# Performance work log

Measured on AMD Instinct MI355X. Metric: run time of the kernel, lower is better.

The kernel has to match this reference:

```python
"""Two-layer YOCO-style hybrid streaming-encoder trunk.

Layer 0 (self part): RMSNorm -> differential attention (two softmax maps per head,
learned lambda, per-head RMS sub-norm) with a shared T5 relative-position bias and a
block-causal chunk mask -> residual; RMSNorm -> squared-ReLU MLP -> residual.
Shared K/V: RMSNorm of the residual stream after the last mixer-A layer (including
its MLP) -> keys, values and per-head forget-gate cumulative log-decay, computed once.
Layer 1 (cross part): RMSNorm -> own query projection -> forgetting attention over the
shared K/V (logit[t,s] += c[t] - c[s], frame-causal s <= t) -> residual; RMSNorm ->
squared-ReLU MLP -> residual. Final RMSNorm.

Input x: (BATCH, SEQ, D_MODEL) float32. Output: (BATCH, SEQ, D_MODEL).
"""
import math
import jax, jax.numpy as jnp
from jax import lax

D_MODEL = 2048
BATCH = 2
SEQ = 16384
DEPTH = 2

CHUNK = 64
Q_BLOCK = 128
N_A_LAYERS = DEPTH // 2
N_B_LAYERS = DEPTH - N_A_LAYERS
HEAD_DIM = 128
DIFF_HEADS = D_MODEL // (2 * HEAD_DIM)
DIFF_VDIM = 2 * HEAD_DIM
FOX_HEADS = D_MODEL // HEAD_DIM
D_FF = 4 * D_MODEL
REL_BUCKETS = 32
REL_MAX_DIST = 128
NORM_EPS = 1e-6
SUBLN_EPS = 1e-5
NEG = -1e30


def rmsnorm(x, g, eps=NORM_EPS):
    xf = x.astype(jnp.float32)
    y = xf * lax.rsqrt(jnp.mean(xf * xf, axis=-1, keepdims=True) + eps)
    return (y * g.astype(jnp.float32)).astype(x.dtype)


def t5_bucket(rel):
    """Bidirectional T5 bucket of rel = key_pos - query_pos (int32)."""
    half = REL_BUCKETS // 2
    max_exact = half // 2
    ret = jnp.where(rel > 0, half, 0)
    n = jnp.abs(rel)
    nf = jnp.maximum(n, 1).astype(jnp.float32)
    large = max_exact + (jnp.log(nf / max_exact) / math.log(REL_MAX_DIST / max_exact)
                         * (half - max_exact)).astype(jnp.int32)
    large = jnp.minimum(large, half - 1)
    return ret + jnp.where(n < max_exact, n, large)


def diff_attention(h, w_qkv, lq1, lk1, lq2, lk2, subln_g, rel_table, lambda_init):
    """Differential attention with T5 bias and block-causal chunk mask.
    h: (B,S,D) normalised input. Returns per-head normalised outputs (B,S,D)."""
    B, S, _ = h.shape
    nb = S // Q_BLOCK
    q, k, v = jnp.split(h @ w_qkv, 3, axis=-1)
    q = q.reshape(B, nb, Q_BLOCK, DIFF_HEADS, 2, HEAD_DIM).transpose(1, 0, 3, 4, 2, 5)
    k = k.reshape(B, S, DIFF_HEADS, 2, HEAD_DIM).transpose(0, 2, 3, 1, 4)
    v = v.reshape(B, S, DIFF_HEADS, DIFF_VDIM).transpose(0, 2, 1, 3)
    f32 = jnp.float32
    lam = (jnp.exp(jnp.sum(lq1.astype(f32) * lk1.astype(f32)))
           - jnp.exp(jnp.sum(lq2.astype(f32) * lk2.astype(f32))) + lambda_init)
    key_pos = jnp.arange(S, dtype=jnp.int32)
    scale = HEAD_DIM ** -0.5

    def block(args):
        qi, bi = args
        q_pos = bi * Q_BLOCK + jnp.arange(Q_BLOCK, dtype=jnp.int32)
        s = jnp.einsum('bhcqd,bhckd->bhcqk', qi, k).astype(f32) * scale
        rel = key_pos[None, :] - q_pos[:, None]
        bias = jnp.transpose(rel_table[t5_bucket(rel)], (2, 0, 1)).astype(f32)
        mask = (key_pos[None, :] // CHUNK) <= (q_pos[:, None] // CHUNK)
        s = jnp.where(mask, s + bias[None, :, None], NEG)
        p = jax.nn.softmax(s, axis=-1)
        a = p[:, :, 0] - lam * p[:, :, 1]
        return jnp.einsum('bhqk,bhkv->bhqv', a.astype(v.dtype), v)

    o = lax.map(block, (q, jnp.arange(nb, dtype=jnp.int32)))
    o = rmsnorm(o, subln_g, SUBLN_EPS) * (1.0 - lambda_init)
    return o.transpose(1, 0, 3, 2, 4).reshape(B, S, D_MODEL)


def shared_kv(h, g, w_k, w_v, w_f, b_f):
    """Shared keys/values/cumulative log-forget from the residual stream."""
    B, S, _ = h.shape
    hn = rmsnorm(h, g)
    k = (hn @ w_k).reshape(B, S, FOX_HEADS, HEAD_DIM).transpose(0, 2, 1, 3)
    v = (hn @ w_v).reshape(B, S, FOX_HEADS, HEAD_DIM).transpose(0, 2, 1, 3)
    log_f = jax.nn.log_sigmoid((hn @ w_f + b_f).astype(jnp.float32))
    c = jnp.cumsum(log_f, axis=1).transpose(0, 2, 1)
    return k, v, c


def forgetting_attention(h, w_q, k, v, c):
    """FoX attention: softmax(q.k/sqrt(d) + c[t] - c[s]) over s <= t."""
    B, S, _ = h.shape
    nb = S // Q_BLOCK
    q = (h @ w_q).reshape(B, nb, Q_BLOCK, FOX_HEADS, HEAD_DIM).transpose(1, 0, 3, 2, 4)
    cq = c.reshape(B, FOX_HEADS, nb, Q_BLOCK).transpose(2, 0, 1, 3)
    key_pos = jnp.arange(S, dtype=jnp.int32)
    scale = HEAD_DIM ** -0.5

    def block(args):
        qi, ci, bi = args
        q_pos = bi * Q_BLOCK + jnp.arange(Q_BLOCK, dtype=jnp.int32)
        s = jnp.einsum('bhqd,bhkd->bhqk', qi, k).astype(jnp.float32) * scale
        mask = key_pos[None, :] <= q_pos[:, None]
        s = jnp.where(mask, s + ci[..., None] - c[:, :, None, :], NEG)
        p = jax.nn.softmax(s, axis=-1)
        return jnp.einsum('bhqk,bhkd->bhqd', p.astype(v.dtype), v)

    o = lax.map(block, (q, cq, jnp.arange(nb, dtype=jnp.int32)))
    return o.transpose(1, 0, 3, 2, 4).reshape(B, S, D_MODEL)


def sq_relu_mlp(h, w_in, w_out):
    return jnp.square(jax.nn.relu(h @ w_in)) @ w_out


def setup_inputs(seed: int = 0) -> dict:
    key = jax.random.key(seed)
    ks = jax.random.split(key, 24)
    D = D_MODEL
    nrm = jax.random.normal
    f32 = jnp.float32
    return {
        "x": nrm(ks[0], (BATCH, SEQ, D), f32),
        "rel_bias_table": 0.5 * nrm(ks[1], (REL_BUCKETS, DIFF_HEADS), f32),
        "attn_norm_g": 1.0 + 0.02 * nrm(ks[2], (DEPTH, D), f32),
        "mlp_norm_g": 1.0 + 0.02 * nrm(ks[3], (DEPTH, D), f32),
        "w_qkv_a": nrm(ks[4], (N_A_LAYERS, D, 3 * D), f32) * D ** -0.5,
        "lam_q1": 0.1 * nrm(ks[5], (N_A_LAYERS, HEAD_DIM), f32),
        "lam_k1": 0.1 * nrm(ks[6], (N_A_LAYERS, HEAD_DIM), f32),
        "lam_q2": 0.1 * nrm(ks[7], (N_A_LAYERS, HEAD_DIM), f32),
        "lam_k2": 0.1 * nrm(ks[8], (N_A_LAYERS, HEAD_DIM), f32),
        "subln_g": 1.0 + 0.02 * nrm(ks[9], (N_A_LAYERS, DIFF_VDIM), f32),
        "w_o_a": nrm(ks[10], (N_A_LAYERS, D, D), f32) * D ** -0.5,
        "kv_norm_g": 1.0 + 0.02 * nrm(ks[11], (D,), f32),
        "w_k_b": nrm(ks[12], (D, D), f32) * D ** -0.5,
        "w_v_b": nrm(ks[13], (D, D), f32) * D ** -0.5,
        "w_f_b": nrm(ks[14], (D, FOX_HEADS), f32) * D ** -0.5,
        "b_f_b": 2.0 + 0.1 * nrm(ks[15], (FOX_HEADS,), f32),
        "w_q_b": nrm(ks[16], (N_B_LAYERS, D, D), f32) * D ** -0.5,
        "w_o_b": nrm(ks[17], (N_B_LAYERS, D, D), f32) * D ** -0.5,
        "w_mlp_in": nrm(ks[18], (DEPTH, D, D_FF), f32) * D ** -0.5,
        "w_mlp_out": nrm(ks[19], (DEPTH, D_FF, D), f32) * D_FF ** -0.5,
        "final_norm_g": 1.0 + 0.02 * nrm(ks[20], (D,), f32),
    }


def reference(x, rel_bias_table, attn_norm_g, mlp_norm_g, w_qkv_a, lam_q1, lam_k1,
              lam_q2, lam_k2, subln_g, w_o_a, kv_norm_g, w_k_b, w_v_b, w_f_b, b_f_b,
              w_q_b, w_o_b, w_mlp_in, w_mlp_out, final_norm_g):
    h = x
    k_sh = v_sh = c_sh = None
    for layer in range(DEPTH):
        hn = rmsnorm(h, attn_norm_g[layer])
        if layer < N_A_LAYERS:
            i = layer
            lambda_init = 0.8 - 0.6 * math.exp(-0.3 * layer)
            o = diff_attention(hn, w_qkv_a[i], lam_q1[i], lam_k1[i], lam_q2[i], lam_k2[i],
                               subln_g[i], rel_bias_table, lambda_init)
            h = h + o @ w_o_a[i]
        else:
            j = layer - N_A_LAYERS
            if j == 0:
                k_sh, v_sh, c_sh = shared_kv(h, kv_norm_g, w_k_b, w_v_b, w_f_b, b_f_b)
            o = forgetting_attention(hn, w_q_b[j], k_sh, v_sh, c_sh)
            h = h + o @ w_o_b[j]
        hn = rmsnorm(h, mlp_norm_g[layer])
        h = h + sq_relu_mlp(hn, w_mlp_in[layer], w_mlp_out[layer])
    return rmsnorm(h, final_norm_g)
```

## Files before the change

kernel.hip:

```cpp
#include <hip/hip_runtime.h>
#include <hip/hip_cooperative_groups.h>
#include <cstdio>
#include <cstdint>
namespace cg = cooperative_groups;
namespace pg8 {
#define PG8_LAS __attribute__((address_space(3)))
typedef unsigned short bf16_t;
typedef short bf16x8 __attribute__((ext_vector_type(8)));
typedef float f32x4 __attribute__((ext_vector_type(4)));
typedef unsigned u32x4 __attribute__((ext_vector_type(4)));
constexpr int BM = 256, BK = 64, HALF = 128, HTB = HALF * BK * 2  , STAGE_BYTES = 8 * HTB, NXCD = 8, WGM = 8;

__host__ __device__ __forceinline__ int lds_byte(int r, int c) { const int st = (r >> 4) * 2 + (c >> 5), rr = r & 15, cc = c & 31, ob = rr * 64 + cc * 2; return st * 1024 + (ob ^ (((ob >> 9) & 1) << 5)); }
__host__ __device__ __forceinline__ void stage_rc(int b, int& R, int& C) { const int st = b / 1024, sb = b % 1024, swz = sb ^ (((sb >> 9) & 1) << 5); R = (st >> 1) * 16 + swz / 64; C = (st & 1) * 32 + (swz % 64) / 2; }
__host__ __device__ __forceinline__ int perm32(int rho) { const int n = rho >> 4, i = rho & 15; return 8 * (i >> 2) + 4 * n + (i & 3); }

struct Unit { int pm, pn; };
struct Gemm { const bf16_t* A; const bf16_t* Bt; int M, N, K; };

struct StaticOrder {
    int nM, nN, nwg, G, c;
    __host__ __device__ void init(int M, int N, int G_, int c_) { nM = M / BM; nN = N / BM; nwg = nM * nN; G = G_; c = c_; }
    __host__ __device__ bool next(int i, Unit& u) const {
        const long L = (long)i * G + c; if (L >= nwg) return false;
        int wgid = (int)L; { const int q = nwg / NXCD, r = nwg % NXCD, xcd = wgid % NXCD, off = wgid / NXCD; wgid = (xcd < r ? xcd * (q + 1) : r * (q + 1) + (xcd - r) * q) + off; }
        const int nig = WGM * nN, gid = wgid / nig, fm = gid * WGM, gsz = (nM - fm) < WGM ? (nM - fm) : WGM;
        u.pm = fm + ((wgid % nig) % gsz); u.pn = (wgid % nig) / gsz; return true;
    }
    __device__ __forceinline__ void a_ready(const Unit&) const {}
    __device__ __forceinline__ void done(const Unit&) const {}
};

__device__ __forceinline__ unsigned cvt_pk_bf16(float lo, float hi) { unsigned r; asm volatile("v_cvt_pk_bf16_f32 %0, %1, %2" : "=v"(r) : "v"(lo), "v"(hi)); return r; }
typedef float f32x2 __attribute__((ext_vector_type(2)));
template <int MODE> struct EpiX {
    static constexpr bool PERM = true, AFTER_DRAIN = false;
    bf16_t* O; int ldc; const float* base; float* out; float* F;
    __device__ __forceinline__ void operator()(const f32x4 (&acc)[2][2][4][2], const Unit& u, int wr, int wc, int fr, int fq) const {
        const int row0 = u.pm * BM + wr * 64 + fr, col0 = u.pn * BM + wc * 32 + 8 * fq;
        const bool ftile = (MODE == 3) && (u.pn * BM >= 6144);
#pragma unroll
        for (int ai = 0; ai < 2; ++ai)
#pragma unroll
            for (int m = 0; m < 4; ++m) { const size_t row = (size_t)(row0 + ai * HALF + m * 16);
#pragma unroll
                for (int bj = 0; bj < 2; ++bj) { f32x4 v0 = acc[ai][bj][m][0], v1 = acc[ai][bj][m][1]; const int col = col0 + bj * HALF;
                    if (MODE == 2) { const float* bp = base + row * ldc + col; float* op = out + row * ldc + col;
                        const f32x4 b0 = *(const f32x4*)bp, b1 = *(const f32x4*)(bp + 4); *(f32x4*)op = b0 + v0; *(f32x4*)(op + 4) = b1 + v1; }
                    else if (ftile) { if (bj == 0 && wc == 0 && fq < 2) { float* fp = F + row * 16 + 8 * fq; *(f32x4*)fp = v0; *(f32x4*)(fp + 4) = v1; } }
                    else { if (MODE == 1) {
#pragma unroll
                            for (int e = 0; e < 4; ++e) { const float a = fmaxf(v0[e], 0.f), b = fmaxf(v1[e], 0.f); v0[e] = a * a; v1[e] = b * b; } }
                        u32x4 w; w.x = cvt_pk_bf16(v0[0], v0[1]); w.y = cvt_pk_bf16(v0[2], v0[3]); w.z = cvt_pk_bf16(v1[0], v1[1]); w.w = cvt_pk_bf16(v1[2], v1[3]);
                        *(u32x4*)(O + row * ldc + col) = w; } }
                if (MODE == 2) asm volatile("" ::: "memory"); }
    }
};
template <class Epi, class Sched, bool ALIGN_EPI = false, bool SP2 = false>
__device__ __forceinline__ void gemm_phase(PG8_LAS unsigned char* lds, const Gemm g, const Sched& S, const Epi& E) {
    int tid = threadIdx.x; asm volatile("" : "+v"(tid));
    const int wid = __builtin_amdgcn_readfirstlane(tid >> 6), lane = tid & 63, wr = wid >> 2, wc = wid & 3, fr = lane & 15, fq = lane >> 4;
    const int K = g.K, nt = K / BK;
    unsigned voffA[2], voffB[2];
#pragma unroll
    for (int i = 0; i < 2; ++i) { int R, C; stage_rc(tid * 16 + i * 8192, R, C); const int Rb = Epi::PERM ? ((R & ~31) + perm32(R & 31)) : R;
        voffA[i] = (unsigned)(R * K + C) * 2u; voffB[i] = (unsigned)(Rb * K + C) * 2u; }
    const size_t kstep = (size_t)(BK * 2);
    const size_t hstep = (size_t)HALF * K * 2;
    const size_t tstep = 2 * hstep;
    const unsigned ldsw = (unsigned)wid * 1024u;
    const int aoff = lds_byte(wr * 64 + fr, fq * 8), boff = lds_byte(wc * 32 + fr, fq * 8);
#define PG8_SA(b, h) (((b) * 2 + (h)) * HTB)
#define PG8_SB(b, h) ((4 + (b) * 2 + (h)) * HTB)
#define PG8_STAGE(bufoff, gbase, voff) do { _Pragma("unroll") for (int _i = 0; _i < 2; ++_i) \
        __builtin_amdgcn_global_load_lds((const unsigned*)((const char*)(gbase) + (voff)[_i]), (PG8_LAS unsigned*)(lds + (bufoff) + ldsw + _i * 8192), 16, 0, 0); } while (0)
#define PG8_LDA(dst, b, h) do { _Pragma("unroll") for (int m = 0; m < 4; ++m) _Pragma("unroll") for (int k = 0; k < 2; ++k) dst[m][k] = *(const PG8_LAS bf16x8*)(lds + PG8_SA(b, h) + aoff + m * 2048 + k * 1024); } while (0)
#define PG8_LDB(dst, b, h) do { _Pragma("unroll") for (int n = 0; n < 2; ++n) _Pragma("unroll") for (int k = 0; k < 2; ++k) dst[n][k] = *(const PG8_LAS bf16x8*)(lds + PG8_SB(b, h) + boff + n * 2048 + k * 1024); } while (0)
#define PG8_MMA(ai, bj, At, Bt) do { __builtin_amdgcn_s_setprio(1); _Pragma("unroll") for (int m = 0; m < 4; ++m) _Pragma("unroll") for (int n = 0; n < 2; ++n) _Pragma("unroll") for (int k = 0; k < 2; ++k) \
        acc[ai][bj][m][n] = __builtin_amdgcn_mfma_f32_16x16x32_bf16(Bt[n][k], At[m][k], acc[ai][bj][m][n], 0, 0, 0); __builtin_amdgcn_s_setprio(0); } while (0)
#define PG8_WAIT_V(n) asm volatile("s_waitcnt vmcnt(" #n ")" ::: "memory")
#define PG8_WAIT_L(n) asm volatile("s_waitcnt lgkmcnt(" #n ")" ::: "memory")
#define PG8_BAR __builtin_amdgcn_s_barrier()
#define PG8_SCHED __builtin_amdgcn_sched_barrier(0)
    Unit cur, nxt; int ui = 0;
    if (!S.next(0, cur)) return;
    f32x4 acc[2][2][4][2];
#pragma unroll
    for (int a = 0; a < 2; ++a)
#pragma unroll
        for (int b = 0; b < 2; ++b)
#pragma unroll
            for (int m = 0; m < 4; ++m)
#pragma unroll
                for (int n = 0; n < 2; ++n) acc[a][b][m][n] = (f32x4){0.f, 0.f, 0.f, 0.f};
    bf16x8 At[4][2], B0[2][2], B1[2][2];
    const char* cA = (const char*)g.A + (size_t)cur.pm * tstep; const char* cB = (const char*)g.Bt + (size_t)cur.pn * tstep;
    S.a_ready(cur);
    if constexpr (SP2) {
        PG8_STAGE(PG8_SB(0, 0), cB, voffB); PG8_STAGE(PG8_SB(0, 1), cB + hstep, voffB); PG8_STAGE(PG8_SA(0, 0), cA, voffA); PG8_STAGE(PG8_SA(0, 1), cA + hstep, voffA);
        if (wr == 1) PG8_BAR;
        PG8_WAIT_V(2); PG8_BAR;
        PG8_STAGE(PG8_SB(1, 0), cB + kstep, voffB); PG8_STAGE(PG8_SA(1, 0), cA + kstep, voffA); PG8_STAGE(PG8_SB(1, 1), cB + hstep + kstep, voffB);
        PG8_WAIT_V(6); PG8_BAR;
    } else {
        PG8_STAGE(PG8_SB(0, 0), cB, voffB); PG8_STAGE(PG8_SA(0, 0), cA, voffA); PG8_STAGE(PG8_SB(0, 1), cB + hstep, voffB); PG8_STAGE(PG8_SA(0, 1), cA + hstep, voffA);
        if (wr == 1) PG8_BAR;
        PG8_WAIT_V(4); PG8_BAR;
// ... 242 lines not shown
    SLOAD_H(nxt, kbn, 0); SBAR();
#pragma unroll
    for (int d0 = 0; d0 < 8; ++d0) S.qr[d0] = LD8((const char*)nxt.Q + qo + d0 * 32);
    SBAR();
    finishSM(pA0, pA1, alA, l_reg, pa0, pa1, pa2, pa3); SBAR();
    pv_tile<0, SK>(o, vb0, pa0, pa1, pa2, pa3, ACT(even ? NT - 2 : NT - 1));
    if (even) { MASKT(pB0, pB1, NT - 1); partialSM(pB0, pB1, m_reg, mnB, alB); __syncthreads(); RESC(alB);
        finishSM(pB0, pB1, alB, l_reg, pa0, pa1, pa2, pa3); SBAR(); pv_tile<1, SK>(o, vb0, pa0, pa1, pa2, pa3, ACT(NT - 1)); }
    SBAR(); SEAM_K0();
    if (hi == 0) li_l[r32] = l_reg; asm volatile("s_waitcnt lgkmcnt(0)" ::: "memory");
    float rli[16];
#pragma unroll
    for (int r = 0; r < 16; ++r) rli[r] = __builtin_amdgcn_rcpf(li_l[crow(r, hi)]);
    char* Ow = (char*)cur.O; const unsigned oo = (unsigned)(((wid * QBLK + 4 * hi) * LDO + r32) * 2);
#pragma unroll
    for (int r = 0; r < 16; ++r) { const unsigned orow = (unsigned)(((r & 3) + 8 * (r >> 2)) * LDO * 2);
#pragma unroll
        for (int d0 = 0; d0 < 4; ++d0) { const float v = o[d0][r] * rli[r];
            const float vn = __shfl_xor(v, 1);
            if ((r32 & 1) == 0) *(unsigned*)(Ow + (oo + orow + d0 * 64)) = cvtpk(v, vn); } }
    __syncthreads();
#undef RESC
#undef KBASE
#undef ACT
#undef MASKT
#undef SEAM_K0
#undef HALF_STEP
}
#undef ROWQ
#undef VMW
#undef VMWN
#undef SLOAD_H
#undef SWRITE_HK
#undef SWRITE_HV
#undef SWRITE_H
#undef LD8
#undef SBAR
#undef KSWZ
#undef KROW
}
#define GAS __attribute__((address_space(1)))
#define LAS __attribute__((address_space(3)))
typedef unsigned short bf16;
typedef unsigned v4u __attribute__((ext_vector_type(4)));
typedef unsigned v2u __attribute__((ext_vector_type(2)));
typedef float f32x4 __attribute__((ext_vector_type(4)));
constexpr int NWAVES = 8;
constexpr int BATCH = 2, SEQ = 16384, DM = 2048, TOK = BATCH * SEQ, FF = 8192, NQKV = 6144, NQKV1 = 6400, FH = 16;
constexpr float NORM_EPS = 1e-6f, SUBLN_EPS = 1e-5f, LAMBDA_INIT = 0.2f;
constexpr size_t MiB = 1u << 20;
constexpr size_t WS_F = 0, WS_CB = 2 * MiB;
constexpr size_t WS_WQKV0 = 4 * MiB, WS_WOA = 28 * MiB, WS_WMI0 = 36 * MiB, WS_WMO0 = 68 * MiB, WS_WQKV1 = 100 * MiB, WS_WOB = 126 * MiB, WS_WMI1 = 134 * MiB, WS_WMO1 = 166 * MiB;
constexpr size_t WS_NRM = 198 * MiB;
constexpr size_t WS_QKV = 200 * MiB;
constexpr size_t WS_OC = 584 * MiB;
constexpr size_t WS_HID = 200 * MiB;
constexpr size_t WS_XN = 840 * MiB;
constexpr size_t WS_END = 968 * MiB;
constexpr int LDS_BYTES = 147456;

__device__ __forceinline__ unsigned char* launder_p(unsigned char* p) { asm volatile("" : "+s"(p)); return p; }
__device__ __forceinline__ unsigned f2bf(float f) { unsigned u = __builtin_bit_cast(unsigned, f); return (u + 0x7fffu + ((u >> 16) & 1u)) >> 16; }
__device__ __forceinline__ unsigned pk2(float lo, float hi) { return f2bf(lo) | (f2bf(hi) << 16); }
__device__ __forceinline__ float bf2f(unsigned short b) { return __builtin_bit_cast(float, (unsigned)b << 16); }
__device__ __forceinline__ float wave_sum(float v) {
#pragma unroll
    for (int o = 1; o < 64; o <<= 1) v += __shfl_xor(v, o);
    return v;
}
__device__ __forceinline__ void transpose_item(const float* W, int K, int N, bf16* WT, int row_off, const float* g, LAS float* scr, int item, int lane) {
    const int nblk = N / 32, kb = item / nblk, nb = item % nblk, k0 = 64 * kb, n0 = 32 * nb;
#pragma unroll 8
    for (int i = 0; i < 32; ++i) { const int kk = 2 * i + (lane >> 5); float v = W[(size_t)(k0 + kk) * N + n0 + (lane & 31)]; if (g) v *= g[k0 + kk]; scr[kk * 33 + (lane & 31)] = v; }
    asm volatile("s_waitcnt lgkmcnt(0)" ::: "memory");
    const int c = lane & 7;
#pragma unroll
    for (int j = 0; j < 4; ++j) { const int n = (lane >> 3) + 8 * j; const LAS float* s = scr + (8 * c) * 33 + n;
        v4u o; o.x = pk2(s[0 * 33], s[1 * 33]); o.y = pk2(s[2 * 33], s[3 * 33]); o.z = pk2(s[4 * 33], s[5 * 33]); o.w = pk2(s[6 * 33], s[7 * 33]);
        *(v4u*)(WT + (size_t)(row_off + n0 + n) * K + k0 + 8 * c) = o; }
    asm volatile("s_waitcnt lgkmcnt(0)" ::: "memory");
}
__device__ __forceinline__ void norm_row_to_bf16(const float* xrow, bf16* orow, int lane) {
    const f32x4* xr = (const f32x4*)xrow + lane;
    f32x4 v[8]; float s = 0.f;
#pragma unroll
    for (int j = 0; j < 8; ++j) { v[j] = xr[64 * j]; s += (v[j].x * v[j].x + v[j].y * v[j].y) + (v[j].z * v[j].z + v[j].w * v[j].w); }
    const float rstd = 1.f / sqrtf(wave_sum(s) * (1.f / DM) + NORM_EPS);
    v2u* o8 = (v2u*)orow + lane;
#pragma unroll
    for (int j = 0; j < 8; ++j) { v2u w; w.x = pk2(v[j].x * rstd, v[j].y * rstd); w.y = pk2(v[j].z * rstd, v[j].w * rstd); o8[64 * j] = w; }
}
__device__ __forceinline__ void norm_phase(const float* src, bf16* dst, int gw, int NGW, int lane) {
    for (int m = gw; m < TOK; m += NGW) norm_row_to_bf16(src + (size_t)m * DM, dst + (size_t)m * DM, lane);
}
__device__ __forceinline__ void final_norm_phase(float* io, const float* g, int gw, int NGW, int lane) {
    for (int m = gw; m < TOK; m += NGW) {
        f32x4* xr = (f32x4*)(io + (size_t)m * DM) + lane; const f32x4* gr = (const f32x4*)g + lane;
        f32x4 v[8]; float s = 0.f;
#pragma unroll
        for (int j = 0; j < 8; ++j) { v[j] = xr[64 * j]; s += (v[j].x * v[j].x + v[j].y * v[j].y) + (v[j].z * v[j].z + v[j].w * v[j].w); }
        const float rstd = 1.f / sqrtf(wave_sum(s) * (1.f / DM) + NORM_EPS);
#pragma unroll
        for (int j = 0; j < 8; ++j) xr[64 * j] = v[j] * rstd * gr[64 * j];
    }
}
__device__ __forceinline__ void combine_phase(const bf16* OC, bf16* O, const float* lq1, const float* lk1, const float* lq2, const float* lk2, const float* sg, int gw, int NGW, int lane) {
    const float s1 = wave_sum(lq1[lane] * lk1[lane] + lq1[lane + 64] * lk1[lane + 64]), s2 = wave_sum(lq2[lane] * lk2[lane] + lq2[lane + 64] * lk2[lane + 64]);
    const float lam = expf(s1) - expf(s2) + LAMBDA_INIT;
    float gs[8];
#pragma unroll
    for (int e = 0; e < 8; ++e) gs[e] = sg[(lane & 31) * 8 + e] * (1.f - LAMBDA_INIT);
    for (int m = gw; m < TOK; m += NGW) {
        const v4u* a = (const v4u*)(OC + (size_t)m * DM) + lane; const v4u* b = (const v4u*)(OC + (size_t)TOK * DM + (size_t)m * DM) + lane; v4u* o = (v4u*)(O + (size_t)m * DM) + lane;
#pragma unroll
        for (int st = 0; st < 4; ++st) { const v4u av = a[64 * st], bv = b[64 * st]; float d[8]; float ss = 0.f;
#pragma unroll
            for (int e = 0; e < 4; ++e) { const unsigned aw = av[e], bw = bv[e];
                d[2 * e] = __builtin_bit_cast(float, aw << 16) - lam * __builtin_bit_cast(float, bw << 16);
                d[2 * e + 1] = __builtin_bit_cast(float, aw & 0xffff0000u) - lam * __builtin_bit_cast(float, bw & 0xffff0000u);
                ss += d[2 * e] * d[2 * e] + d[2 * e + 1] * d[2 * e + 1]; }
#pragma unroll
            for (int of = 1; of < 32; of <<= 1) ss += __shfl_xor(ss, of);
            const float rstd = 1.f / sqrtf(ss * (1.f / 256.f) + SUBLN_EPS);
            v4u w; w.x = pk2(d[0] * rstd * gs[0], d[1] * rstd * gs[1]); w.y = pk2(d[2] * rstd * gs[2], d[3] * rstd * gs[3]);
            w.z = pk2(d[4] * rstd * gs[4], d[5] * rstd * gs[5]); w.w = pk2(d[6] * rstd * gs[6], d[7] * rstd * gs[7]); o[64 * st] = w; }
    }
}
__device__ __forceinline__ void cumsum_phase(const float* F, const float* bfb, float* CB, LAS unsigned char* lds, int bx, int G, int tid) {
    LAS double* sc = (LAS double*)lds;
    for (int bh = bx; bh < BATCH * FH; bh += G) {
        const int b = bh / FH, h = bh % FH; const float bias = bfb[h];
        const float* fp = F + ((size_t)b * SEQ + (size_t)tid * 32) * FH + h;
        float ls[32]; double run = 0.0;
#pragma unroll
        for (int i = 0; i < 32; ++i) { const float x = fp[(size_t)i * FH] + bias; ls[i] = fminf(x, 0.f) - log1pf(expf(-fabsf(x))); run += (double)ls[i]; }
        sc[tid] = run; __syncthreads();
        int cur = 0;
        for (int of = 1; of < 512; of <<= 1) { double v = sc[cur * 512 + tid]; if (tid >= of) v += sc[cur * 512 + tid - of]; sc[(cur ^ 1) * 512 + tid] = v; cur ^= 1; __syncthreads(); }
        double acc = sc[cur * 512 + tid] - run;
        float* op = CB + (size_t)bh * SEQ + (size_t)tid * 32;
#pragma unroll
        for (int i = 0; i < 32; ++i) { acc += (double)ls[i]; op[i] = (float)(-acc * 11.313708498984761); }
        __syncthreads();
    }
}

__device__ __forceinline__ void rownorm_phase(const bf16* QKV, unsigned* NRM, int bx, int G, int tid) {
    for (int vw = bx; vw < 256; vw += G) {
        const int bh = vw >> 3, part = vw & 7, b = bh >> 4, h = bh & 15;
        const char* base = (const char*)(QKV + ((size_t)b * SEQ + (size_t)part * 2048) * NQKV + h * 128);
        const unsigned vo = (unsigned)(((tid >> 4) * NQKV + (tid & 15) * 8) * 2);
        float mq = 0.f, mk = 0.f;
#pragma unroll 4
        for (int it = 0; it < 64; ++it) {
            const char* rp = base + (size_t)it * 32 * NQKV * 2;
            const v4u qv = *(const v4u*)(rp + vo), kv = *(const v4u*)(rp + vo + 2048 * 2);
            float sq = 0.f, sk = 0.f;
#pragma unroll
            for (int e = 0; e < 4; ++e) { const float a0 = __builtin_bit_cast(float, qv[e] << 16), a1 = __builtin_bit_cast(float, qv[e] & 0xffff0000u), b0 = __builtin_bit_cast(float, kv[e] << 16), b1 = __builtin_bit_cast(float, kv[e] & 0xffff0000u);
                sq += a0 * a0 + a1 * a1; sk += b0 * b0 + b1 * b1; }
#pragma unroll
            for (int of = 1; of < 16; of <<= 1) { sq += __shfl_xor(sq, of); sk += __shfl_xor(sk, of); }
            mq = fmaxf(mq, sq); mk = fmaxf(mk, sk);
        }
        mq = fmaxf(mq, __shfl_xor(mq, 16)); mq = fmaxf(mq, __shfl_xor(mq, 32)); mk = fmaxf(mk, __shfl_xor(mk, 16)); mk = fmaxf(mk, __shfl_xor(mk, 32));
        if ((tid & 63) == 0) { atomicMax(NRM + bh * 2, __float_as_uint(mq)); atomicMax(NRM + bh * 2 + 1, __float_as_uint(mk)); }
    }
}

struct Args { const float* in[21]; float* out; unsigned char* ws; };
template <int MODE> __device__ __forceinline__ bool attn_item(int i, int G, int bx, int& s, int& x) {
    constexpr int NS = MODE == 0 ? 64 : 32;
    if ((G & 7) == 0) { const int xcd = bx & 7, k = bx >> 3, kpx = G >> 3; const int idx = k + i * kpx; if (idx >= (NS / 8) * 32) return false; s = (idx >> 5) * 8 + xcd; x = idx & 31; return true; }
    const int L = bx + i * G; if (L >= NS * 32) return false; s = L >> 5; x = L & 31; return true;
}
template <int MODE> __device__ __forceinline__ att::BlockRef attn_ref(int s, int qb, int jlo, const bf16* QKV, bf16* Obuf, const float* CB) {
    att::BlockRef r; r.P0 = qb * 256; r.jlo = jlo;
    if (MODE == 0) { const int xcd = s & 7, sl = s >> 3, vh = sl & 1, c = (sl >> 1) & 1, bh = xcd * 2 + ((sl >> 2) & 1), b = bh >> 3, h = bh & 7;
        const bf16* base = QKV + (size_t)b * SEQ * NQKV;
        r.Q = base + (size_t)r.P0 * NQKV + h * 256 + c * 128; r.K = base + 2048 + h * 256 + c * 128; r.V = base + 4096 + h * 256 + vh * 128;
        r.O = Obuf + (size_t)c * TOK * DM + ((size_t)b * SEQ + r.P0) * DM + h * 256 + vh * 128; r.CB = nullptr; r.h = h; }
    else { const int b = s >> 4, h = s & 15; const bf16* base = QKV + (size_t)b * SEQ * NQKV;
        r.Q = base + (size_t)r.P0 * NQKV + h * 128; r.K = base + 2048 + h * 128; r.V = base + 4096 + h * 128;
        r.O = Obuf + ((size_t)b * SEQ + r.P0) * DM + h * 128; r.CB = CB + (size_t)s * SEQ; r.h = 0; }
    return r;
}
template <int MODE> __device__ __forceinline__ void attn_phase(char* lds, const bf16* QKV, bf16* Obuf, const float* CB, const unsigned* NRM, int G, int bx) {
    int* jt = (int*)(lds + att::OFF_TB);
    if (MODE == 1) {
        int tid = threadIdx.x; asm volatile("" : "+v"(tid)); const int w = __builtin_amdgcn_readfirstlane(tid >> 6), lane = tid & 63;
        if (tid < 64) jt[tid] = 0;
        __syncthreads();
        for (int e = w; e < 64; e += 8) { int s, x; if (!attn_item<MODE>(e >> 1, G, bx, s, x)) break;
            const int qb = (e & 1) ? 63 - x : x, jmax = qb * 4; const float* cb = CB + (size_t)s * SEQ;
            const float qn = sqrtf(__uint_as_float(NRM[s * 2])) * 1.01f, kn = sqrtf(__uint_as_float(NRM[s * 2 + 1])) * 1.01f;
            const float thr = cb[qb * 256] - 110.f * 11.313708498984761f - 2.f * qn * kn;
            int need = 0;
            for (int j0 = jmax - 1; j0 >= 0; j0 -= 64) { const int j = j0 - lane; const bool c = (j >= 0) && (cb[(j >= 0 ? j : 0) * 64 + 63] >= thr);
                const unsigned long long m = __ballot(c); const int n = __builtin_popcountll(m); need += n; if (n < 64) break; }
            if (lane == 0) jt[e] = jmax - need; }
        __syncthreads();
    }
    int i = 0, pass = 0, s = 0, x = 0;
    if (!attn_item<MODE>(0, G, bx, s, x)) return;
    att::BlockRef cur = attn_ref<MODE>(s, x, (MODE == 1) ? jt[0] : 0, QKV, Obuf, CB);
    att::Seam S;
    att::attn_prime<MODE>(cur, lds, S);
    for (;;) {
        int sn = s, xn = x, in = i, passn = pass + 1; bool last = false;
        if (pass == 1) { passn = 0; in = i + 1; if (!attn_item<MODE>(in, G, bx, sn, xn)) last = true; }
        const int jl = (MODE == 1 && in < 32) ? jt[in * 2 + passn] : 0;
        const att::BlockRef nxt = last ? cur : attn_ref<MODE>(sn, passn ? 63 - xn : xn, jl, QKV, Obuf, CB);
        att::attn_block<MODE>(cur, nxt, lds, S);
        if (last) break;
        cur = nxt; s = sn; x = xn; i = in; pass = passn;
    }
}

__global__ void __launch_bounds__(NWAVES * 64, 2) yoco_fwd(Args args) {
    extern __shared__ __attribute__((aligned(16))) unsigned char lds[];
    cg::grid_group grid = cg::this_grid();
    LAS unsigned char* ldsl = (LAS unsigned char*)lds;
    const int G = gridDim.x, bx = blockIdx.x, NGW = G * NWAVES;
    int tid, lane, wave, gw;
#define FRESH() do { tid = threadIdx.x; asm volatile("" : "+v"(tid)); lane = tid & 63; wave = __builtin_amdgcn_readfirstlane(tid >> 6); gw = bx * NWAVES + wave; } while (0)
    FRESH();
#define WSP(T, off) ((T*)(launder_p(args.ws) + (off)))
#define Wqkv0 WSP(bf16, WS_WQKV0)
#define Woa WSP(bf16, WS_WOA)
#define Wmi0 WSP(bf16, WS_WMI0)
#define Wmo0 WSP(bf16, WS_WMO0)
#define Wqkv1 WSP(bf16, WS_WQKV1)
#define Wob WSP(bf16, WS_WOB)
#define Wmi1 WSP(bf16, WS_WMI1)
#define Wmo1 WSP(bf16, WS_WMO1)
#define QKV WSP(bf16, WS_QKV)
#define OC WSP(bf16, WS_OC)
#define HID WSP(bf16, WS_HID)
#define XN WSP(bf16, WS_XN)
#define Fb WSP(float, WS_F)
#define CB WSP(float, WS_CB)
#define NRM WSP(unsigned, WS_NRM)
#define out ((float*)launder_p((unsigned char*)args.out))
#define XIN ((const float*)launder_p((unsigned char*)args.in[0]))

    {
        LAS float* scr = (LAS float*)(ldsl + wave * 16384);
        bf16* const wqkv1 = Wqkv1;
        const float* ag = args.in[2]; const float* mg = args.in[3]; const float* kg = args.in[11];
        constexpr int I_QKV = (DM / 64) * (NQKV / 32), I_DD = (DM / 64) * (DM / 32), I_MI = (DM / 64) * (FF / 32), I_MO = (FF / 64) * (DM / 32);
        constexpr int NITEMS = I_QKV + 5 * I_DD + 2 * I_MI + 2 * I_MO;
        for (int it = gw; it < NITEMS; it += NGW) {
            int r = it;
            if (r < I_QKV) { transpose_item(args.in[4], DM, NQKV, Wqkv0, 0, ag, scr, r, lane); continue; } r -= I_QKV;
            if (r < I_DD) { transpose_item(args.in[10], DM, DM, Woa, 0, nullptr, scr, r, lane); continue; } r -= I_DD;
            if (r < I_DD) { transpose_item(args.in[16], DM, DM, wqkv1, 0, ag + DM, scr, r, lane); continue; } r -= I_DD;
            if (r < I_DD) { transpose_item(args.in[12], DM, DM, wqkv1, DM, kg, scr, r, lane); continue; } r -= I_DD;
            if (r < I_DD) { transpose_item(args.in[13], DM, DM, wqkv1, 2 * DM, kg, scr, r, lane); continue; } r -= I_DD;
            if (r < I_DD) { transpose_item(args.in[17], DM, DM, Wob, 0, nullptr, scr, r, lane); continue; } r -= I_DD;
            if (r < I_MI) { transpose_item(args.in[18], DM, FF, Wmi0, 0, mg, scr, r, lane); continue; } r -= I_MI;
            if (r < I_MI) { transpose_item(args.in[18] + (size_t)DM * FF, DM, FF, Wmi1, 0, mg + DM, scr, r, lane); continue; } r -= I_MI;
            if (r < I_MO) { transpose_item(args.in[19], FF, DM, Wmo0, 0, nullptr, scr, r, lane); continue; } r -= I_MO;
            transpose_item(args.in[19] + (size_t)FF * DM, FF, DM, Wmo1, 0, nullptr, scr, r, lane);
        }
        { const float* wf = args.in[14]; const int gt = bx * 512 + tid, NT_ = G * 512;
          for (int e = gt; e < (NQKV1 - NQKV) * DM; e += NT_) { const int n = e / DM, k = e % DM; wqkv1[(size_t)(NQKV + n) * DM + k] = (n < FH) ? (bf16)f2bf(wf[(size_t)k * FH + n] * kg[k]) : (bf16)0; } }
        if (bx == 0 && tid < 64) NRM[tid] = 0u;
        norm_phase(XIN, XN, gw, NGW, lane);
    }
    grid.sync();
    { pg8::Gemm g{XN, Wqkv0, TOK, NQKV, DM}; pg8::StaticOrder S; S.init(TOK, NQKV, G, bx);
      pg8::EpiX<0> E{QKV, NQKV, nullptr, nullptr, nullptr};
      pg8::gemm_phase<pg8::EpiX<0>, pg8::StaticOrder, PG8_ALIGN, PG8_SP2>(ldsl, g, S, E); }
    grid.sync();
    {
      FRESH(); const float* tab = args.in[1]; float* tb = (float*)(lds + att::OFF_TB);
      for (int idx = tid; idx < 2048; idx += 512) { const int h = idx >> 8, rel = (idx & 255) - 192; const int n = rel < 0 ? -rel : rel;
          int bk = n < 8 ? n : 8 + (n >= 12) + (n >= 16) + (n >= 23) + (n >= 32) + (n >= 46) + (n >= 64) + (n >= 91); if (rel > 0) bk += 16;
          tb[idx] = (tab[bk * 8 + h] - tab[15 * 8 + h]) * 11.313708498984761f; }
      __syncthreads();
#ifndef NO_ATT0
      attn_phase<0>((char*)lds, QKV, OC, nullptr, nullptr, G, bx);
#endif
    }
    grid.sync();
    FRESH(); combine_phase(OC, XN, args.in[5], args.in[6], args.in[7], args.in[8], args.in[9], gw, NGW, lane);
    grid.sync();
    { pg8::Gemm g{XN, Woa, TOK, DM, DM}; pg8::StaticOrder S; S.init(TOK, DM, G, bx);
      pg8::EpiX<2> E{nullptr, DM, XIN, out, nullptr};
      pg8::gemm_phase<pg8::EpiX<2>, pg8::StaticOrder, PG8_ALIGN, PG8_SP2>(ldsl, g, S, E); }
    grid.sync();
    FRESH(); norm_phase(out, XN, gw, NGW, lane);
    grid.sync();
    { pg8::Gemm g{XN, Wmi0, TOK, FF, DM}; pg8::StaticOrder S; S.init(TOK, FF, G, bx);
      pg8::EpiX<1> E{HID, FF, nullptr, nullptr, nullptr};
      pg8::gemm_phase<pg8::EpiX<1>, pg8::StaticOrder, PG8_ALIGN, PG8_SP2>(ldsl, g, S, E); }
    grid.sync();
    { pg8::Gemm g{HID, Wmo0, TOK, DM, FF}; pg8::StaticOrder S; S.init(TOK, DM, G, bx);
      pg8::EpiX<2> E{nullptr, DM, out, out, nullptr};
      pg8::gemm_phase<pg8::EpiX<2>, pg8::StaticOrder, PG8_ALIGN, PG8_SP2>(ldsl, g, S, E); }
    grid.sync();
    FRESH(); norm_phase(out, XN, gw, NGW, lane);
    grid.sync();
    { pg8::Gemm g{XN, Wqkv1, TOK, NQKV1, DM}; pg8::StaticOrder S; S.init(TOK, NQKV1, G, bx);
      pg8::EpiX<3> E{QKV, NQKV, nullptr, nullptr, Fb};
      pg8::gemm_phase<pg8::EpiX<3>, pg8::StaticOrder, PG8_ALIGN, PG8_SP2>(ldsl, g, S, E); }
    grid.sync();
#ifndef NO_CUM
    FRESH(); cumsum_phase(Fb, args.in[15], CB, ldsl, bx, G, tid);
    rownorm_phase(QKV, NRM, bx, G, tid);
#endif
    grid.sync();
#ifndef NO_ATT1
    attn_phase<1>((char*)lds, QKV, XN, CB, NRM, G, bx);
#endif
    grid.sync();
    { pg8::Gemm g{XN, Wob, TOK, DM, DM}; pg8::StaticOrder S; S.init(TOK, DM, G, bx);
      pg8::EpiX<2> E{nullptr, DM, out, out, nullptr};
      pg8::gemm_phase<pg8::EpiX<2>, pg8::StaticOrder, PG8_ALIGN, PG8_SP2>(ldsl, g, S, E); }
    grid.sync();
    FRESH(); norm_phase(out, XN, gw, NGW, lane);
    grid.sync();
    { pg8::Gemm g{XN, Wmi1, TOK, FF, DM}; pg8::StaticOrder S; S.init(TOK, FF, G, bx);
      pg8::EpiX<1> E{HID, FF, nullptr, nullptr, nullptr};
      pg8::gemm_phase<pg8::EpiX<1>, pg8::StaticOrder, PG8_ALIGN, PG8_SP2>(ldsl, g, S, E); }
    grid.sync();
    { pg8::Gemm g{HID, Wmo1, TOK, DM, FF}; pg8::StaticOrder S; S.init(TOK, DM, G, bx);
      pg8::EpiX<2> E{nullptr, DM, out, out, nullptr};
      pg8::gemm_phase<pg8::EpiX<2>, pg8::StaticOrder, PG8_ALIGN, PG8_SP2>(ldsl, g, S, E); }
    grid.sync();
    FRESH(); final_norm_phase(out, args.in[20], gw, NGW, lane);
}

#undef out
#undef XIN
extern "C" void kernel_launch(void* const* d_in, const int* in_sizes, int n_in, void* d_out, int out_size, void* d_ws, size_t ws_size, hipStream_t stream) {
    static int grid = 0;
    if (grid == 0) {
        if (n_in != 21 || in_sizes[0] != TOK * DM || out_size != TOK * DM || ws_size < WS_END) { fprintf(stderr, "kernel_launch: unexpected shapes (n_in %d, in0 %d, out %d, ws %zu)\n", n_in, n_in > 0 ? in_sizes[0] : -1, out_size, ws_size); grid = -1; return; }
        int dev = 0, cus = 0, per_cu = 0;
        (void)hipGetDevice(&dev); (void)hipDeviceGetAttribute(&cus, hipDeviceAttributeMultiprocessorCount, dev);
        if (hipFuncSetAttribute((const void*)yoco_fwd, hipFuncAttributeMaxDynamicSharedMemorySize, LDS_BYTES) != hipSuccess) { fprintf(stderr, "kernel_launch: hipFuncSetAttribute failed\n"); grid = -1; return; }
        if (hipOccupancyMaxActiveBlocksPerMultiprocessor(&per_cu, (const void*)yoco_fwd, NWAVES * 64, LDS_BYTES) != hipSuccess || per_cu < 1) { fprintf(stderr, "kernel_launch: occupancy query gives %d\n", per_cu); per_cu = 1; }
        (void)hipGetLastError();
        grid = cus > 0 ? cus : 256;
    }
    if (grid < 0) return;
    Args a{};
    for (int i = 0; i < 21; ++i) a.in[i] = (const float*)d_in[i];
    a.out = (float*)d_out; a.ws = (unsigned char*)d_ws;
    void* kargs[] = {&a};
    hipError_t e = hipLaunchCooperativeKernel((const void*)yoco_fwd, dim3(grid), dim3(NWAVES * 64), kargs, LDS_BYTES, stream);
    if (e != hipSuccess) fprintf(stderr, "kernel_launch: cooperative launch failed: %s (grid %d)\n", hipGetErrorString(e), grid);
}
```

Baseline: 12.13 ms.

## Fuse RMSNorm into GEMM epilogues and replace grid.sync with XCD-hierarchical barrier

Residual GEMM epilogues now also write an unnormalised bf16 copy of the residual stream and atomically accumulate per-row sums of squares. The following GEMM epilogues apply the reciprocal RMS scale to their outputs, which removes the four standalone norm passes and their grid syncs. The final norm reuses the accumulated sums instead of recomputing them. grid.sync is replaced by a custom two-level barrier (per-XCD counters, then a top-level counter) with a spin timeout. This adds atomics, a memset per launch, and changed bf16 rounding, since the gain vector is folded into the weights and normalisation is applied after the matmul.

```diff
diff --git a/kernel.hip b/kernel.hip
--- a/kernel.hip
+++ b/kernel.hip
@@ -33,9 +33,9 @@
 
 __device__ __forceinline__ unsigned cvt_pk_bf16(float lo, float hi) { unsigned r; asm volatile("v_cvt_pk_bf16_f32 %0, %1, %2" : "=v"(r) : "v"(lo), "v"(hi)); return r; }
 typedef float f32x2 __attribute__((ext_vector_type(2)));
-template <int MODE> struct EpiX {
+template <int MODE, bool RS_IN, bool COPY, bool SUMSQ> struct EpiX {
     static constexpr bool PERM = true, AFTER_DRAIN = false;
-    bf16_t* O; int ldc; const float* base; float* out; float* F;
+    bf16_t* O; int ldc; const float* base; float* out; float* F; const float* rs_in; float* rs_out;
     __device__ __forceinline__ void operator()(const f32x4 (&acc)[2][2][4][2], const Unit& u, int wr, int wc, int fr, int fq) const {
         const int row0 = u.pm * BM + wr * 64 + fr, col0 = u.pn * BM + wc * 32 + 8 * fq;
         const bool ftile = (MODE == 3) && (u.pn * BM >= 6144);
@@ -43,16 +43,22 @@
         for (int ai = 0; ai < 2; ++ai)
 #pragma unroll
             for (int m = 0; m < 4; ++m) { const size_t row = (size_t)(row0 + ai * HALF + m * 16);
+                float rs = 1.f; if (RS_IN) rs = 1.f / sqrtf(rs_in[row] * (1.f / 2048.f) + 1e-6f);
+                float ss = 0.f;
 #pragma unroll
                 for (int bj = 0; bj < 2; ++bj) { f32x4 v0 = acc[ai][bj][m][0], v1 = acc[ai][bj][m][1]; const int col = col0 + bj * HALF;
+                    if (RS_IN) { v0 = v0 * rs; v1 = v1 * rs; }
                     if (MODE == 2) { const float* bp = base + row * ldc + col; float* op = out + row * ldc + col;
-                        const f32x4 b0 = *(const f32x4*)bp, b1 = *(const f32x4*)(bp + 4); *(f32x4*)op = b0 + v0; *(f32x4*)(op + 4) = b1 + v1; }
+                        const f32x4 b0 = *(const f32x4*)bp, b1 = *(const f32x4*)(bp + 4); v0 = b0 + v0; v1 = b1 + v1; *(f32x4*)op = v0; *(f32x4*)(op + 4) = v1;
+                        if (SUMSQ) ss += (v0[0] * v0[0] + v0[1] * v0[1]) + (v0[2] * v0[2] + v0[3] * v0[3]) + (v1[0] * v1[0] + v1[1] * v1[1]) + (v1[2] * v1[2] + v1[3] * v1[3]);
+                        if (COPY) { u32x4 w; w.x = cvt_pk_bf16(v0[0], v0[1]); w.y = cvt_pk_bf16(v0[2], v0[3]); w.z = cvt_pk_bf16(v1[0], v1[1]); w.w = cvt_pk_bf16(v1[2], v1[3]); *(u32x4*)(O + row * ldc + col) = w; } }
                     else if (ftile) { if (bj == 0 && wc == 0 && fq < 2) { float* fp = F + row * 16 + 8 * fq; *(f32x4*)fp = v0; *(f32x4*)(fp + 4) = v1; } }
                     else { if (MODE == 1) {
 #pragma unroll
                             for (int e = 0; e < 4; ++e) { const float a = fmaxf(v0[e], 0.f), b = fmaxf(v1[e], 0.f); v0[e] = a * a; v1[e] = b * b; } }
                         u32x4 w; w.x = cvt_pk_bf16(v0[0], v0[1]); w.y = cvt_pk_bf16(v0[2], v0[3]); w.z = cvt_pk_bf16(v1[0], v1[1]); w.w = cvt_pk_bf16(v1[2], v1[3]);
                         *(u32x4*)(O + row * ldc + col) = w; } }
+                if (SUMSQ) { ss += __shfl_xor(ss, 16); ss += __shfl_xor(ss, 32); if (fq == 0) atomicAdd(rs_out + row, ss); }
                 if (MODE == 2) asm volatile("" ::: "memory"); }
     }
 };
@@ -401,6 +407,9 @@
 constexpr size_t WS_F = 0, WS_CB = 2 * MiB;
 constexpr size_t WS_WQKV0 = 4 * MiB, WS_WOA = 28 * MiB, WS_WMI0 = 36 * MiB, WS_WMO0 = 68 * MiB, WS_WQKV1 = 100 * MiB, WS_WOB = 126 * MiB, WS_WMI1 = 134 * MiB, WS_WMO1 = 166 * MiB;
 constexpr size_t WS_NRM = 198 * MiB;
+constexpr size_t WS_RS = 198 * MiB + 65536;
+constexpr size_t WS_BAR = 199 * MiB;
+constexpr size_t WS_HB = 712 * MiB;
 constexpr size_t WS_QKV = 200 * MiB;
 constexpr size_t WS_OC = 584 * MiB;
 constexpr size_t WS_HID = 200 * MiB;
@@ -442,15 +451,12 @@
 __device__ __forceinline__ void norm_phase(const float* src, bf16* dst, int gw, int NGW, int lane) {
     for (int m = gw; m < TOK; m += NGW) norm_row_to_bf16(src + (size_t)m * DM, dst + (size_t)m * DM, lane);
 }
-__device__ __forceinline__ void final_norm_phase(float* io, const float* g, int gw, int NGW, int lane) {
+__device__ __forceinline__ void final_norm_phase(float* io, const float* g, const float* rs, int gw, int NGW, int lane) {
     for (int m = gw; m < TOK; m += NGW) {
         f32x4* xr = (f32x4*)(io + (size_t)m * DM) + lane; const f32x4* gr = (const f32x4*)g + lane;
-        f32x4 v[8]; float s = 0.f;
-#pragma unroll
-        for (int j = 0; j < 8; ++j) { v[j] = xr[64 * j]; s += (v[j].x * v[j].x + v[j].y * v[j].y) + (v[j].z * v[j].z + v[j].w * v[j].w); }
-        const float rstd = 1.f / sqrtf(wave_sum(s) * (1.f / DM) + NORM_EPS);
-#pragma unroll
-        for (int j = 0; j < 8; ++j) xr[64 * j] = v[j] * rstd * gr[64 * j];
+        const float rstd = 1.f / sqrtf(rs[m] * (1.f / DM) + NORM_EPS);
+#pragma unroll
+        for (int j = 0; j < 8; ++j) xr[64 * j] = xr[64 * j] * rstd * gr[64 * j];
     }
 }
 __device__ __forceinline__ void combine_phase(const bf16* OC, bf16* O, const float* lq1, const float* lk1, const float* lq2, const float* lk2, const float* sg, int gw, int NGW, int lane) {
@@ -515,6 +521,74 @@
         mq = fmaxf(mq, __shfl_xor(mq, 16)); mq = fmaxf(mq, __shfl_xor(mq, 32)); mk = fmaxf(mk, __shfl_xor(mk, 16)); mk = fmaxf(mk, __shfl_xor(mk, 32));
         if ((tid & 63) == 0) { atomicMax(NRM + bh * 2, __float_as_uint(mq)); atomicMax(NRM + bh * 2 + 1, __float_as_uint(mk)); }
     }
+}
+
+#define XB_TMO      128
+#define XB_XCNT(j)  (256  + 64 * (j))
+#define XB_XSUB(j)  (1280 + 64 * (j))
+#define XB_XGEN(j)  (2304 + 64 * (j))
+#define XB_TOP      3328
+#define XB_TOPGEN   3392
+#define XCD_BAR_WORDS 3456
+#define XB_SPIN_CAP (1u << 18)
+
+__device__ __forceinline__ unsigned xb_ld(unsigned* p)              { return __hip_atomic_load(p, __ATOMIC_RELAXED, __HIP_MEMORY_SCOPE_AGENT); }
+__device__ __forceinline__ unsigned xb_add(unsigned* p, unsigned v) { return __hip_atomic_fetch_add(p, v, __ATOMIC_RELAXED, __HIP_MEMORY_SCOPE_AGENT); }
+__device__ __forceinline__ unsigned xb_xcc_id() { return (unsigned)__builtin_amdgcn_s_getreg((3 << 11) | 20) & 0xFu; }
+#define XB_SPIN(cond, bar) do { unsigned _sp = 0; while (cond) { __builtin_amdgcn_s_sleep(1); \
+    if ((++_sp & 255u) == 0u) { if (xb_ld(&(bar)[XB_TMO])) break; if (_sp > XB_SPIN_CAP) { atomicAdd(&(bar)[XB_TMO], 1u); break; } } } } while (0)
+
+struct XcdBarrier {
+    unsigned* bar; unsigned x;
+    volatile LAS unsigned* st;
+};
+
+__device__ __forceinline__ XcdBarrier xcd_barrier_post(unsigned* bar, volatile LAS unsigned* st) {
+    XcdBarrier b; b.bar = bar; b.x = xb_xcc_id(); b.st = st;
+    if (threadIdx.x == 0) (void)xb_add(&bar[XB_XCNT(b.x)], 1u);
+    return b;
+}
+__device__ __forceinline__ void xcd_barrier_complete(unsigned* bar, unsigned x, unsigned& nloc, unsigned& nx) {
+    const unsigned G = gridDim.x * gridDim.y * gridDim.z;
+    unsigned sum, cnt, mine, sp = 0u;
+    for (;;) {
+        sum = 0u; cnt = 0u; mine = 0u;
+#pragma unroll
+        for (unsigned j = 0; j < 16; ++j) { const unsigned c = xb_ld(&bar[XB_XCNT(j)]); sum += c; cnt += (c > 0u) ? 1u : 0u; mine = (j == x) ? c : mine; }
+        if (sum == G) break;
+        __builtin_amdgcn_s_sleep(1);
+        if ((++sp & 255u) == 0u) { if (xb_ld(&bar[XB_TMO])) break; if (sp > XB_SPIN_CAP) { atomicAdd(&bar[XB_TMO], 1u); break; } }
+    }
+    nloc = mine > 0u ? mine : 1u; nx = cnt > 0u ? cnt : 1u;
+}
+
+__device__ __forceinline__ void xcd_barrier(const XcdBarrier& b) {
+    asm volatile("s_waitcnt vmcnt(0)" ::: "memory");
+    __syncthreads();
+    if (threadIdx.x == 0) {
+        unsigned* bar = b.bar;
+        __builtin_amdgcn_s_waitcnt(0);
+        unsigned nloc = b.st[0], nx = b.st[1];
+        if (nloc == 0u) { xcd_barrier_complete(bar, b.x, nloc, nx); b.st[0] = nloc; b.st[1] = nx; }
+        const unsigned old = xb_add(&bar[XB_XSUB(b.x)], 1u);
+        const unsigned gen = old / nloc;
+        if (old + 1u == (gen + 1u) * nloc) {
+            __builtin_amdgcn_fence(__ATOMIC_RELEASE, "agent");
+            asm volatile("s_waitcnt vmcnt(0)" ::: "memory");
+            const unsigned og = xb_add(&bar[XB_TOP], 1u);
+            const unsigned tg = og / nx;
+            if (og + 1u == (tg + 1u) * nx) xb_add(&bar[XB_TOPGEN], 1u);
+            else XB_SPIN(xb_ld(&bar[XB_TOPGEN]) == tg, bar);
+            __builtin_amdgcn_fence(__ATOMIC_ACQUIRE, "agent");
+            xb_add(&bar[XB_XGEN(b.x)], 1u);
+            asm volatile("s_waitcnt vmcnt(0)" ::: "memory");
+        } else {
+            XB_SPIN(xb_ld(&bar[XB_XGEN(b.x)]) == gen, bar);
+            __builtin_amdgcn_fence(__ATOMIC_ACQUIRE, "agent");
+            asm volatile("s_waitcnt vmcnt(0)" ::: "memory");
+        }
+    }
+    __syncthreads();
 }
 
 struct Args { const float* in[21]; float* out; unsigned char* ws; };
@@ -590,8 +664,14 @@
 #define Fb WSP(float, WS_F)
 #define CB WSP(float, WS_CB)
 #define NRM WSP(unsigned, WS_NRM)
+#define RS WSP(float, WS_RS)
+#define HB WSP(bf16, WS_HB)
 #define out ((float*)launder_p((unsigned char*)args.out))
 #define XIN ((const float*)launder_p((unsigned char*)args.in[0]))
+    volatile LAS unsigned* xst = (volatile LAS unsigned*)(ldsl + LDS_BYTES - 64);
+    if (tid < 2) xst[tid] = 0u;
+    __syncthreads();
+    const XcdBarrier xbar = xcd_barrier_post(WSP(unsigned, WS_BAR), xst);
 
     {
         LAS float* scr = (LAS float*)(ldsl + wave * 16384);
@@ -615,70 +695,48 @@
         { const float* wf = args.in[14]; const int gt = bx * 512 + tid, NT_ = G * 512;
           for (int e = gt; e < (NQKV1 - NQKV) * DM; e += NT_) { const int n = e / DM, k = e % DM; wqkv1[(size_t)(NQKV + n) * DM + k] = (n < FH) ? (bf16)f2bf(wf[(size_t)k * FH + n] * kg[k]) : (bf16)0; } }
         if (bx == 0 && tid < 64) NRM[tid] = 0u;
+        { float* rsz = RS; for (int e = bx * 512 + tid; e < 4 * TOK; e += G * 512) rsz[e] = 0.f; }
         norm_phase(XIN, XN, gw, NGW, lane);
     }
     grid.sync();
-    { pg8::Gemm g{XN, Wqkv0, TOK, NQKV, DM}; pg8::StaticOrder S; S.init(TOK, NQKV, G, bx);
-      pg8::EpiX<0> E{QKV, NQKV, nullptr, nullptr, nullptr};
-      pg8::gemm_phase<pg8::EpiX<0>, pg8::StaticOrder, PG8_ALIGN, PG8_SP2>(ldsl, g, S, E); }
-    grid.sync();
+#define GSYNC() xcd_barrier(xbar)
+#define GEMM_PHASE(EPI, A_, B_, N_, K_, ...) do { pg8::Gemm g{A_, B_, TOK, N_, K_}; pg8::StaticOrder S; S.init(TOK, N_, G, bx); EPI E{__VA_ARGS__}; \
+        pg8::gemm_phase<EPI, pg8::StaticOrder, PG8_ALIGN, PG8_SP2>(ldsl, g, S, E); } while (0)
+    typedef pg8::EpiX<0, false, false, false> EpiQKV0; typedef pg8::EpiX<3, true, false, false> EpiQKV1; typedef pg8::EpiX<1, true, false, false> EpiMlpIn;
+    typedef pg8::EpiX<2, false, true, true> EpiRes; typedef pg8::EpiX<2, false, false, true> EpiResLast;
+    GEMM_PHASE(EpiQKV0, XN, Wqkv0, NQKV, DM, QKV, NQKV, nullptr, nullptr, nullptr, nullptr, nullptr);
+    GSYNC();
     {
       FRESH(); const float* tab = args.in[1]; float* tb = (float*)(lds + att::OFF_TB);
       for (int idx = tid; idx < 2048; idx += 512) { const int h = idx >> 8, rel = (idx & 255) - 192; const int n = rel < 0 ? -rel : rel;
           int bk = n < 8 ? n : 8 + (n >= 12) + (n >= 16) + (n >= 23) + (n >= 32) + (n >= 46) + (n >= 64) + (n >= 91); if (rel > 0) bk += 16;
           tb[idx] = (tab[bk * 8 + h] - tab[15 * 8 + h]) * 11.313708498984761f; }
       __syncthreads();
-#ifndef NO_ATT0
       attn_phase<0>((char*)lds, QKV, OC, nullptr, nullptr, G, bx);
-#endif
-    }
-    grid.sync();
+    }
+    GSYNC();
     FRESH(); combine_phase(OC, XN, args.in[5], args.in[6], args.in[7], args.in[8], args.in[9], gw, NGW, lane);
-    grid.sync();
-    { pg8::Gemm g{XN, Woa, TOK, DM, DM}; pg8::StaticOrder S; S.init(TOK, DM, G, bx);
-      pg8::EpiX<2> E{nullptr, DM, XIN, out, nullptr};
-      pg8::gemm_phase<pg8::EpiX<2>, pg8::StaticOrder, PG8_ALIGN, PG8_SP2>(ldsl, g, S, E); }
-    grid.sync();
-    FRESH(); norm_phase(out, XN, gw, NGW, lane);
-    grid.sync();
-    { pg8::Gemm g{XN, Wmi0, TOK, FF, DM}; pg8::StaticOrder S; S.init(TOK, FF, G, bx);
-      pg8::EpiX<1> E{HID, FF, nullptr, nullptr, nullptr};
-      pg8::gemm_phase<pg8::EpiX<1>, pg8::StaticOrder, PG8_ALIGN, PG8_SP2>(ldsl, g, S, E); }
-    grid.sync();
-    { pg8::Gemm g{HID, Wmo0, TOK, DM, FF}; pg8::StaticOrder S; S.init(TOK, DM, G, bx);
-      pg8::EpiX<2> E{nullptr, DM, out, out, nullptr};
-      pg8::gemm_phase<pg8::EpiX<2>, pg8::StaticOrder, PG8_ALIGN, PG8_SP2>(ldsl, g, S, E); }
-    grid.sync();
-    FRESH(); norm_phase(out, XN, gw, NGW, lane);
-    grid.sync();
-    { pg8::Gemm g{XN, Wqkv1, TOK, NQKV1, DM}; pg8::StaticOrder S; S.init(TOK, NQKV1, G, bx);
-      pg8::EpiX<3> E{QKV, NQKV, nullptr, nullptr, Fb};
-      pg8::gemm_phase<pg8::EpiX<3>, pg8::StaticOrder, PG8_ALIGN, PG8_SP2>(ldsl, g, S, E); }
-    grid.sync();
-#ifndef NO_CUM
+    GSYNC();
+    GEMM_PHASE(EpiRes, XN, Woa, DM, DM, HB, DM, XIN, out, nullptr, nullptr, RS);
+    GSYNC();
+    GEMM_PHASE(EpiMlpIn, HB, Wmi0, FF, DM, HID, FF, nullptr, nullptr, nullptr, RS, nullptr);
+    GSYNC();
+    GEMM_PHASE(EpiRes, HID, Wmo0, DM, FF, XN, DM, out, out, nullptr, nullptr, RS + TOK);
+    GSYNC();
+    GEMM_PHASE(EpiQKV1, XN, Wqkv1, NQKV1, DM, QKV, NQKV, nullptr, nullptr, Fb, RS + TOK, nullptr);
+    GSYNC();
     FRESH(); cumsum_phase(Fb, args.in[15], CB, ldsl, bx, G, tid);
     rownorm_phase(QKV, NRM, bx, G, tid);
-#endif
-    grid.sync();
-#ifndef NO_ATT1
+    GSYNC();
     attn_phase<1>((char*)lds, QKV, XN, CB, NRM, G, bx);
-#endif
-    grid.sync();
-    { pg8::Gemm g{XN, Wob, TOK, DM, DM}; pg8::StaticOrder S; S.init(TOK, DM, G, bx);
-      pg8::EpiX<2> E{nullptr, DM, out, out, nullptr};
-      pg8::gemm_phase<pg8::EpiX<2>, pg8::StaticOrder, PG8_ALIGN, PG8_SP2>(ldsl, g, S, E); }
-    grid.sync();
-    FRESH(); norm_phase(out, XN, gw, NGW, lane);
-    grid.sync();
-    { pg8::Gemm g{XN, Wmi1, TOK, FF, DM}; pg8::StaticOrder S; S.init(TOK, FF, G, bx);
-      pg8::EpiX<1> E{HID, FF, nullptr, nullptr, nullptr};
-      pg8::gemm_phase<pg8::EpiX<1>, pg8::StaticOrder, PG8_ALIGN, PG8_SP2>(ldsl, g, S, E); }
-    grid.sync();
-    { pg8::Gemm g{HID, Wmo1, TOK, DM, FF}; pg8::StaticOrder S; S.init(TOK, DM, G, bx);
-      pg8::EpiX<2> E{nullptr, DM, out, out, nullptr};
-      pg8::gemm_phase<pg8::EpiX<2>, pg8::StaticOrder, PG8_ALIGN, PG8_SP2>(ldsl, g, S, E); }
-    grid.sync();
-    FRESH(); final_norm_phase(out, args.in[20], gw, NGW, lane);
+    GSYNC();
+    GEMM_PHASE(EpiRes, XN, Wob, DM, DM, HB, DM, out, out, nullptr, nullptr, RS + 2 * TOK);
+    GSYNC();
+    GEMM_PHASE(EpiMlpIn, HB, Wmi1, FF, DM, HID, FF, nullptr, nullptr, nullptr, RS + 2 * TOK, nullptr);
+    GSYNC();
+    GEMM_PHASE(EpiResLast, HID, Wmo1, DM, FF, nullptr, DM, out, out, nullptr, nullptr, RS + 3 * TOK);
+    GSYNC();
+    FRESH(); final_norm_phase(out, args.in[20], RS + 3 * TOK, gw, NGW, lane);
 }
 
 #undef out
@@ -695,6 +753,7 @@
         grid = cus > 0 ? cus : 256;
     }
     if (grid < 0) return;
+    if (hipMemsetAsync((char*)d_ws + WS_BAR, 0, 16384, stream) != hipSuccess) { fprintf(stderr, "kernel_launch: hipMemsetAsync failed\n"); return; }
     Args a{};
     for (int i = 0; i < 21; ++i) a.in[i] = (const float*)d_in[i];
     a.out = (float*)d_out; a.ws = (unsigned char*)d_ws;
```

After: 11.90 ms. Within noise of the previous version (-1.9%).
